# Optimization experiments

Hardware: AMD Instinct MI355X
Metric: run time of the kernel (lower is better)

Reference implementation:

```python
import math
import jax, jax.numpy as jnp
from jax import lax

D_MODEL = 1024
BATCH = 32
SEQ = 2048
DEPTH = 1
DEC_BATCH = 32
DEC_SEQ = 16
PAST_LEN = 1024

CHUNK = 64
Q_BLOCK = 128
MIX_WIDTH = D_MODEL
ATTN_WIDTH = MIX_WIDTH // 2
CONV_WIDTH = MIX_WIDTH - ATTN_WIDTH
N_HEADS_A = 4
V_HEAD_DIM = ATTN_WIDTH // N_HEADS_A
QK_HEAD_DIM = V_HEAD_DIM // 2
ROT_DIM = QK_HEAD_DIM // 4
ROPE_THETA = 500000.0
SC_WIDTH = 3
N_MEM = 256
N_HEADS_X = 4
X_HEAD_DIM = D_MODEL // N_HEADS_X
D_FF = 2816
FFN_CONV_WIDTH = 3
EPS = 1e-6
Q_COLS = N_HEADS_A * 2 * QK_HEAD_DIM
K_COLS = N_HEADS_A * 2 * QK_HEAD_DIM
V_COLS = N_HEADS_A * V_HEAD_DIM
IN_PROJ = Q_COLS + K_COLS + V_COLS + 3 * CONV_WIDTH


def lambda_init_fn(layer_idx):
    return 0.8 - 0.6 * math.exp(-0.3 * layer_idx)


def rms_norm(x, g):
    xf = x.astype(jnp.float32)
    y = xf * lax.rsqrt(jnp.mean(xf * xf, axis=-1, keepdims=True) + EPS)
    return (y * g.astype(jnp.float32)).astype(x.dtype)


def rope_partial(t, pos):
    half = ROT_DIM // 2
    inv = 1.0 / (ROPE_THETA ** (jnp.arange(half, dtype=jnp.float32) * 2.0 / ROT_DIM))
    ang = pos.astype(jnp.float32)[:, None] * inv[None, :]
    cos = jnp.cos(ang)[None, :, None, None, :]
    sin = jnp.sin(ang)[None, :, None, None, :]
    tr = t[..., :ROT_DIM].astype(jnp.float32)
    x1, x2 = tr[..., :half], tr[..., half:]
    rot = jnp.concatenate([x1 * cos - x2 * sin, x2 * cos + x1 * sin], axis=-1).astype(t.dtype)
    return jnp.concatenate([rot, t[..., ROT_DIM:]], axis=-1)


def causal_dwconv(u, state, w):
    k_w = w.shape[0]
    t_len = u.shape[1]
    full = jnp.concatenate([state.astype(u.dtype), u], axis=1)
    y = w[0] * full[:, 0:t_len]
    for j in range(1, k_w):
        y = y + w[j] * full[:, j:j + t_len]
    return y, full[:, -(k_w - 1):]


def diff_lambda(lq1, lk1, lq2, lk2, lam_init):
    f = jnp.float32
    return (jnp.exp(jnp.sum(lq1.astype(f) * lk1.astype(f)))
            - jnp.exp(jnp.sum(lq2.astype(f) * lk2.astype(f))) + lam_init)


def diff_combine(s, v, lam):
    p = jax.nn.softmax(s, axis=-1)
    a = p[:, :, 0] - lam * p[:, :, 1]
    return jnp.einsum('bhqk,bkhe->bqhe', a.astype(v.dtype), v)


def diff_attn_prompt(q, k, v, lam):
    b, s_len = q.shape[0], q.shape[1]
    nblk = s_len // Q_BLOCK
    scale = QK_HEAD_DIM ** -0.5
    key_chunk = jnp.arange(s_len) // CHUNK
    qb = q.reshape(b, nblk, Q_BLOCK, N_HEADS_A, 2, QK_HEAD_DIM).swapaxes(0, 1)

    def block(args):
        q_blk, i = args
        s = jnp.einsum('bqhmd,bkhmd->bhmqk', q_blk, k,
                       preferred_element_type=jnp.float32) * scale
        q_chunk = (i * Q_BLOCK + jnp.arange(Q_BLOCK)) // CHUNK
        mask = q_chunk[:, None] >= key_chunk[None, :]
        s = jnp.where(mask, s, -jnp.inf)
        return diff_combine(s, v, lam)

    out = lax.map(block, (qb, jnp.arange(nblk)))
    return out.swapaxes(0, 1).reshape(b, s_len, N_HEADS_A, V_HEAD_DIM)


def diff_attn_sample(q, k_all, v_all, lam):
    scale = QK_HEAD_DIM ** -0.5
    s = jnp.einsum('bqhmd,bkhmd->bhmqk', q, k_all,
                   preferred_element_type=jnp.float32) * scale
    return diff_combine(s, v_all, lam)


def mem_kv(mem, g_mem, w_xk, w_xv):
    b, n = mem.shape[0], mem.shape[1]
    m = rms_norm(mem, g_mem)
    mk = (m @ w_xk).reshape(b, n, N_HEADS_X, X_HEAD_DIM)
    mv = (m @ w_xv).reshape(b, n, N_HEADS_X, X_HEAD_DIM)
    return mk, mv


def layer(x, pos, past_k, past_v, sc_state, ffn_state, mem_k, mem_v, lam_init,
          g_mix, w_in, lq1, lk1, lq2, lk2, g_sub, w_sc, w_out,
          g_x, w_xq, w_xo, g_ffn, w_up, w_gate, w_ffconv, w_down):
    b, t_len = x.shape[0], x.shape[1]
    h = rms_norm(x, g_mix)
    proj = h @ w_in
    c1 = Q_COLS
    c2 = c1 + K_COLS
    c3 = c2 + V_COLS
    c4 = c3 + CONV_WIDTH
    c5 = c4 + CONV_WIDTH
    q, k, v, bg, cg, xh = jnp.split(proj, [c1, c2, c3, c4, c5], axis=-1)
    q = rope_partial(q.reshape(b, t_len, N_HEADS_A, 2, QK_HEAD_DIM), pos)
    k = rope_partial(k.reshape(b, t_len, N_HEADS_A, 2, QK_HEAD_DIM), pos)
    v = v.reshape(b, t_len, N_HEADS_A, V_HEAD_DIM)
    lam = diff_lambda(lq1, lk1, lq2, lk2, lam_init)
    if past_k is None:
        o = diff_attn_prompt(q, k, v, lam)
    else:
        k_all = jnp.concatenate([past_k.astype(k.dtype), k], axis=1)
        v_all = jnp.concatenate([past_v.astype(v.dtype), v], axis=1)
        o = diff_attn_sample(q, k_all, v_all, lam)
    o = (rms_norm(o, g_sub) * (1.0 - lam_init)).reshape(b, t_len, ATTN_WIDTH)
    conv_y, new_sc = causal_dwconv(cg * xh, sc_state, w_sc)
    y_sc = bg * conv_y
    x = x + jnp.concatenate([o, y_sc], axis=-1) @ w_out
    hq = (rms_norm(x, g_x) @ w_xq).reshape(b, t_len, N_HEADS_X, X_HEAD_DIM)
    s = jnp.einsum('bthd,bmhd->bhtm', hq, mem_k.astype(hq.dtype),
                   preferred_element_type=jnp.float32) * (X_HEAD_DIM ** -0.5)
    p = jax.nn.softmax(s, axis=-1)
    xo = jnp.einsum('bhtm,bmhd->bthd', p.astype(x.dtype), mem_v.astype(x.dtype))
    x = x + xo.reshape(b, t_len, D_MODEL) @ w_xo
    hf = rms_norm(x, g_ffn)
    u_c, new_ffn = causal_dwconv(hf @ w_up, ffn_state, w_ffconv)
    x = x + (jax.nn.silu(u_c) * (hf @ w_gate)) @ w_down
    return x, k, v, new_sc, new_ffn


def setup_inputs(seed: int = 0) -> dict:
    key = jax.random.key(seed)
    ks = jax.random.split(key, 40)
    f = jnp.float32

    def nrm(i, shape, scale=1.0):
        return jax.random.normal(ks[i], shape, f) * scale

    def gain(i, n):
        return 1.0 + 0.02 * jax.random.normal(ks[i], (DEPTH, n), f)

    return {
        "x_prompt": nrm(0, (BATCH, SEQ, D_MODEL)),
        "x_sample": nrm(1, (DEC_BATCH, DEC_SEQ, D_MODEL)),
        "cache_attn_k": nrm(2, (DEPTH, DEC_BATCH, PAST_LEN, N_HEADS_A, 2, QK_HEAD_DIM)),
        "cache_attn_v": nrm(3, (DEPTH, DEC_BATCH, PAST_LEN, N_HEADS_A, V_HEAD_DIM)),
        "state_short_conv": nrm(4, (DEPTH, DEC_BATCH, SC_WIDTH - 1, CONV_WIDTH)),
        "state_ffn_conv": nrm(5, (DEPTH, DEC_BATCH, FFN_CONV_WIDTH - 1, D_FF)),
        "cache_mem_k": nrm(6, (DEPTH, DEC_BATCH, N_MEM, N_HEADS_X, X_HEAD_DIM)),
        "cache_mem_v": nrm(7, (DEPTH, DEC_BATCH, N_MEM, N_HEADS_X, X_HEAD_DIM)),
        "mem_prompt": nrm(8, (BATCH, N_MEM, D_MODEL)),
        "g_mix": gain(9, D_MODEL),
        "w_in": nrm(10, (DEPTH, D_MODEL, IN_PROJ), D_MODEL ** -0.5),
        "lam_q1": nrm(11, (DEPTH, QK_HEAD_DIM), 0.1),
        "lam_k1": nrm(12, (DEPTH, QK_HEAD_DIM), 0.1),
        "lam_q2": nrm(13, (DEPTH, QK_HEAD_DIM), 0.1),
        "lam_k2": nrm(14, (DEPTH, QK_HEAD_DIM), 0.1),
        "g_sub": gain(15, V_HEAD_DIM),
        "w_sc": nrm(16, (DEPTH, SC_WIDTH, CONV_WIDTH), SC_WIDTH ** -0.5),
        "w_out": nrm(17, (DEPTH, MIX_WIDTH, D_MODEL), MIX_WIDTH ** -0.5),
        "g_mem": gain(18, D_MODEL),
        "g_x": gain(19, D_MODEL),
        "w_xq": nrm(20, (DEPTH, D_MODEL, D_MODEL), D_MODEL ** -0.5),
        "w_xk": nrm(21, (DEPTH, D_MODEL, D_MODEL), D_MODEL ** -0.5),
        "w_xv": nrm(22, (DEPTH, D_MODEL, D_MODEL), D_MODEL ** -0.5),
        "w_xo": nrm(23, (DEPTH, D_MODEL, D_MODEL), D_MODEL ** -0.5),
        "g_ffn": gain(24, D_MODEL),
        "w_up": nrm(25, (DEPTH, D_MODEL, D_FF), D_MODEL ** -0.5),
        "w_gate": nrm(26, (DEPTH, D_MODEL, D_FF), D_MODEL ** -0.5),
        "w_ffconv": nrm(27, (DEPTH, FFN_CONV_WIDTH, D_FF), FFN_CONV_WIDTH ** -0.5),
        "w_down": nrm(28, (DEPTH, D_FF, D_MODEL), D_FF ** -0.5),
        "g_final": 1.0 + 0.02 * jax.random.normal(ks[29], (D_MODEL,), f),
    }


def reference(x_prompt, x_sample, cache_attn_k, cache_attn_v, state_short_conv, state_ffn_conv,
              cache_mem_k, cache_mem_v, mem_prompt,
              g_mix, w_in, lam_q1, lam_k1, lam_q2, lam_k2, g_sub, w_sc, w_out,
              g_mem, g_x, w_xq, w_xk, w_xv, w_xo, g_ffn, w_up, w_gate, w_ffconv, w_down,
              g_final):
    b_p, s_len = x_prompt.shape[0], x_prompt.shape[1]
    b_s, t_len = x_sample.shape[0], x_sample.shape[1]
    past_len = cache_attn_k.shape[2]
    pos_p = jnp.arange(s_len, dtype=jnp.int32)
    pos_s = past_len + jnp.arange(t_len, dtype=jnp.int32)

    hp, hs = x_prompt, x_sample
    kp_l, vp_l, scp_l, ffp_l, mkp_l, mvp_l = [], [], [], [], [], []
    ks_l, vs_l, scs_l, ffs_l = [], [], [], []
    for l in range(DEPTH):
        lam_init = lambda_init_fn(l)
        shared = (g_mix[l], w_in[l], lam_q1[l], lam_k1[l], lam_q2[l], lam_k2[l], g_sub[l],
                  w_sc[l], w_out[l], g_x[l], w_xq[l], w_xo[l], g_ffn[l], w_up[l], w_gate[l],
                  w_ffconv[l], w_down[l])
        mk_p, mv_p = mem_kv(mem_prompt, g_mem[l], w_xk[l], w_xv[l])
        sc0 = jnp.zeros((b_p, SC_WIDTH - 1, CONV_WIDTH), hp.dtype)
        ff0 = jnp.zeros((b_p, FFN_CONV_WIDTH - 1, D_FF), hp.dtype)
        hp, k_p, v_p, sc_p, ff_p = layer(hp, pos_p, None, None, sc0, ff0, mk_p, mv_p,
                                         lam_init, *shared)
        kp_l.append(k_p); vp_l.append(v_p); scp_l.append(sc_p); ffp_l.append(ff_p)
        mkp_l.append(mk_p); mvp_l.append(mv_p)
        hs, k_s, v_s, sc_s, ff_s = layer(hs, pos_s, cache_attn_k[l], cache_attn_v[l],
                                         state_short_conv[l], state_ffn_conv[l],
                                         cache_mem_k[l], cache_mem_v[l], lam_init, *shared)
        ks_l.append(k_s); vs_l.append(v_s); scs_l.append(sc_s); ffs_l.append(ff_s)

    y_prompt = rms_norm(hp, g_final)
    y_sample = rms_norm(hs, g_final)
    return (y_prompt, y_sample,
            jnp.stack(kp_l), jnp.stack(vp_l), jnp.stack(scp_l), jnp.stack(ffp_l),
            jnp.stack(mkp_l), jnp.stack(mvp_l),
            jnp.stack(ks_l), jnp.stack(vs_l), jnp.stack(scs_l), jnp.stack(ffs_l))
```

## Files before the change

kernel.hip:

```cpp
#include <hip/hip_runtime.h>
#include <hip/hip_cooperative_groups.h>
#include <cstdio>
#include <cstdint>
namespace cg = cooperative_groups;

#define LAS __attribute__((address_space(3)))
typedef unsigned short bf16_t;
typedef short bf16x8 __attribute__((ext_vector_type(8)));
typedef short s16x4 __attribute__((ext_vector_type(4)));
typedef float f32x4 __attribute__((ext_vector_type(4)));
typedef float f32x2 __attribute__((ext_vector_type(2)));
typedef float f32x16 __attribute__((ext_vector_type(16)));
typedef unsigned u32x4 __attribute__((ext_vector_type(4)));
typedef unsigned u32x2 __attribute__((ext_vector_type(2)));

constexpr int DM = 1024, NB = 32, SEQ = 2048, DECT = 16, PAST = 1024;
constexpr int MP = NB * SEQ, MS = NB * DECT, RT = MP + MS;
constexpr int NTILE_P = MP / 256, NTILE = RT / 256;
constexpr int NH = 4, QKD = 64, VD = 128, NMEM = 256, XD = 256, DFF = 2816, INP = 3072, CW = 512;
constexpr int MMEM = NB * NMEM;
constexpr float EPS = 1e-6f;
constexpr float LAM_INIT = 0.2f;
constexpr int P1W = 2560;

// ... 136 lines not shown
__device__ __forceinline__ f32x4 oth4(const f32x4 v, int odd) { f32x4 r; r[0] = other16(v[0], odd); r[1] = other16(v[1], odd); r[2] = other16(v[2], odd); r[3] = other16(v[3], odd); return r; }
__device__ __forceinline__ void store8_f32(float* p  , const f32x4 v0, const f32x4 v1, int fq) {
    f32x4 x, y;
#pragma unroll
    for (int j = 0; j < 4; ++j) { auto r = __builtin_amdgcn_permlane16_swap(__float_as_uint(v0[j]), __float_as_uint(v1[j]), false, false); x[j] = __uint_as_float(r[0]); y[j] = __uint_as_float(r[1]); }
    float* q = p + 16 * (fq >> 1) + 4 * (fq & 1);
    __builtin_nontemporal_store(x, (f32x4*)q); __builtin_nontemporal_store(y, (f32x4*)(q + 8));
}
struct PreNone {};
struct Pre8 { float v[8]; };
__device__ __forceinline__ Pre8 load8rows(const float* __restrict__ p, int row0) {
    Pre8 r;
#pragma unroll
    for (int i = 0; i < 8; ++i) r.v[i] = p[row0 + (i >> 2) * 128 + (i & 3) * 16];
    return r;
}
__device__ __forceinline__ void rope_cs(int pos, int n, f32x4& c, f32x4& s) {
    const float fp = (float)pos;
    const f32x4 k = n == 0 ? (f32x4){1.5915494309e-01f, 3.0863763405e-02f, 5.9851857127e-03f, 1.1606636412e-03f} : (f32x4){2.2507907904e-04f, 4.3647952793e-05f, 8.4643308082e-06f, 1.6414262628e-06f};
#pragma unroll
    for (int j = 0; j < 4; ++j) { const float r = __builtin_amdgcn_fractf(fp * k[j]); c[j] = __builtin_amdgcn_cosf(r); s[j] = __builtin_amdgcn_sinf(r); }
}

struct EpiInProj {
    static constexpr bool PERM = true, EARLY = true;
    typedef Pre8 Pre;
    const float* ssq;
    bf16_t* p1;
    float* out;
    __device__ __forceinline__ Pre prefetch(const Unit& u, int wr, int wc, int fr, int fq) const { return load8rows(ssq, u.pm * 256 + wr * 64 + fr); }
    __device__ __forceinline__ void operator()(Acc& acc, const Unit& u, const Pre& pre, int wr, int wc, int fr, int fq) const {
        const int pn = u.pn, row0 = u.pm * 256 + wr * 64 + fr;
        const int cl = 32 * wc + 8 * fq;
#pragma unroll
        for (int ai = 0; ai < 2; ++ai)
#pragma unroll
            for (int m = 0; m < 4; ++m) {
                const int row = row0 + ai * 128 + m * 16;
                const float rs = rsqrtf(pre.v[ai * 4 + m] * (1.0f / DM) + EPS);
                bf16_t* prow = p1 + (size_t)row * P1W;
                if (pn < 4) {
                    f32x4 c0, c1, s0, s1; const int pos = row_pos(row);
                    if ((wc & 1) == 0) { rope_cs(pos, 0, c0, s0); rope_cs(pos, 1, c1, s1); }
                    float* orow = (pn >= 2) ? (row < MP ? out + O_KP + (size_t)row * 512 : out + O_KS + (size_t)(row - MP) * 512) : nullptr;
#pragma unroll
                    for (int bj = 0; bj < 2; ++bj) {
                        f32x4 v0 = acc[ai][bj][m][0] * rs, v1 = acc[ai][bj][m][1] * rs;
                        if ((wc & 1) == 0) {
                            const f32x4 o0 = oth4(v0, fq & 1), o1 = oth4(v1, fq & 1);
                            if (fq == 0) { v0 = v0 * c0 - o0 * s0; v1 = v1 * c1 - o1 * s1; }
                            else if (fq == 1) { v0 = v0 * c0 + o0 * s0; v1 = v1 * c1 + o1 * s1; }
                        }
                        const int c = (pn & 1) * 256 + bj * 128 + cl;
                        if (pn >= 2 && u.pm >= NTILE_P) store8_f32(orow + c - 8 * fq, v0, v1, fq);
                        *(u32x4*)(prow + (pn >> 1) * 512 + c) = pack8(v0, v1);
                    }
                } else if (pn < 6) {
                    float* orow = row < MP ? out + O_VP + (size_t)row * 512 : out + O_VS + (size_t)(row - MP) * 512;
#pragma unroll
                    for (int bj = 0; bj < 2; ++bj) {
                        const f32x4 v0 = acc[ai][bj][m][0] * rs, v1 = acc[ai][bj][m][1] * rs;
                        const int c = (pn & 1) * 256 + bj * 128 + cl;
                        if (u.pm >= NTILE_P) store8_f32(orow + c - 8 * fq, v0, v1, fq);
                        *(u32x4*)(prow + 1024 + c) = pack8(v0, v1);
                    }
                } else if (pn < 8) {
#pragma unroll
                    for (int bj = 0; bj < 2; ++bj) {
                        const f32x4 v0 = acc[ai][bj][m][0] * rs, v1 = acc[ai][bj][m][1] * rs;
                        const int c = (pn & 1) * 256 + bj * 128 + cl;
                        *(u32x4*)(prow + 1536 + c) = pack8(v0, v1);
                    }
                } else {
                    const float rs2 = rs * rs;
                    const f32x4 v0 = acc[ai][0][m][0] * acc[ai][1][m][0] * rs2, v1 = acc[ai][0][m][1] * acc[ai][1][m][1] * rs2;
                    const int c = (pn - 8) * 128 + cl;
                    *(u32x4*)(prow + 2048 + c) = pack8(v0, v1);
                    if (row < MP) { const int t = row & (SEQ - 1); if (t >= SEQ - 2) { float* o = out + O_SCP + ((size_t)(row >> 11) * 2 + (t - (SEQ - 2))) * CW + c; *(f32x4*)o = v0; *(f32x4*)(o + 4) = v1; } }
                    else { const int t = (row - MP) & (DECT - 1); if (t >= DECT - 2) { float* o = out + O_SCS + ((size_t)((row - MP) >> 4) * 2 + (t - (DECT - 2))) * CW + c; *(f32x4*)o = v0; *(f32x4*)(o + 4) = v1; } }
                }
            }
    }
};

struct EpiMemKV {
    static constexpr bool PERM = true, EARLY = true;
    typedef Pre8 Pre;
    const float* ssq; bf16_t* mk; bf16_t* mv; float* out;
    __device__ __forceinline__ Pre prefetch(const Unit& u, int wr, int wc, int fr, int fq) const { return load8rows(ssq, u.pm * 256 + wr * 64 + fr); }
    __device__ __forceinline__ void operator()(Acc& acc, const Unit& u, const Pre& pre, int wr, int wc, int fr, int fq) const {
        const int pn = u.pn, row0 = u.pm * 256 + wr * 64 + fr, cl = 32 * wc + 8 * fq;
        float* ob = out + (pn < 4 ? O_MK : O_MV); bf16_t* bb = pn < 4 ? mk : mv;
#pragma unroll
        for (int ai = 0; ai < 2; ++ai)
#pragma unroll
            for (int m = 0; m < 4; ++m) {
                const int row = row0 + ai * 128 + m * 16;
                const float rs = rsqrtf(pre.v[ai * 4 + m] * (1.0f / DM) + EPS);
#pragma unroll
                for (int bj = 0; bj < 2; ++bj) {
                    const f32x4 v0 = acc[ai][bj][m][0] * rs, v1 = acc[ai][bj][m][1] * rs;
                    const int c = (pn & 3) * 256 + bj * 128 + cl;
                    *(u32x4*)(bb + (size_t)row * DM + c) = pack8(v0, v1);
                }
            }
    }
};

struct EpiResidual {
    static constexpr bool PERM = true, EARLY = false;
    typedef PreNone Pre;
    bf16_t* XB; float* ssp;
    __device__ __forceinline__ Pre prefetch(const Unit&, int, int, int, int) const { return Pre{}; }
    __device__ __forceinline__ void operator()(Acc& acc, const Unit& u, const Pre&, int wr, int wc, int fr, int fq) const {
        const int row0 = u.pm * 256 + wr * 64 + fr, col0 = u.pn * 256 + wc * 32 + 8 * fq;
        bf16_t* xb = XB + (size_t)row0 * DM + col0;
        u32x4 old[8][2];
#pragma unroll
        for (int g = 0; g < 8; ++g)
#pragma unroll
            for (int bj = 0; bj < 2; ++bj) old[g][bj] = *(const u32x4*)(xb + (size_t)((g >> 2) * 128 + (g & 3) * 16) * DM + bj * 128);
#pragma unroll
        for (int g = 0; g < 8; ++g) {
            const int ai = g >> 2, m = g & 3, row = row0 + ai * 128 + m * 16; float ss = 0.f;
#pragma unroll
            for (int bj = 0; bj < 2; ++bj) {
                const u32x4 o = old[g][bj]; f32x4 v0, v1;
                v0[0] = __uint_as_float(o.x << 16) + acc[ai][bj][m][0][0]; v0[1] = __uint_as_float(o.x & 0xffff0000u) + acc[ai][bj][m][0][1]; v0[2] = __uint_as_float(o.y << 16) + acc[ai][bj][m][0][2]; v0[3] = __uint_as_float(o.y & 0xffff0000u) + acc[ai][bj][m][0][3];
                v1[0] = __uint_as_float(o.z << 16) + acc[ai][bj][m][1][0]; v1[1] = __uint_as_float(o.z & 0xffff0000u) + acc[ai][bj][m][1][1]; v1[2] = __uint_as_float(o.w << 16) + acc[ai][bj][m][1][2]; v1[3] = __uint_as_float(o.w & 0xffff0000u) + acc[ai][bj][m][1][3];
                ss += ((v0[0] * v0[0] + v0[1] * v0[1]) + (v0[2] * v0[2] + v0[3] * v0[3])) + ((v1[0] * v1[0] + v1[1] * v1[1]) + (v1[2] * v1[2] + v1[3] * v1[3]));
                *(u32x4*)(xb + (size_t)(ai * 128 + m * 16) * DM + bj * 128) = pack8(v0, v1);
            }
            ss = xor32_sum(xor16_sum(ss));
            if (fq == 0) ssp[(size_t)row * 16 + u.pn * 4 + wc] = ss;
        }
    }
};
struct EpiResidualOut {
    static constexpr bool PERM = false, EARLY = false;
    typedef PreNone Pre;
    const bf16_t* XB; float* X; float* ssp;
    __device__ __forceinline__ Pre prefetch(const Unit&, int, int, int, int) const { return Pre{}; }
    __device__ __forceinline__ void operator()(Acc& acc, const Unit& u, const Pre&, int wr, int wc, int fr, int fq) const {
        const int row0 = u.pm * 256 + wr * 64 + fr, col0 = u.pn * 256 + wc * 32 + 4 * fq;
        const bf16_t* xb = XB + (size_t)row0 * DM + col0;
        u32x2 old[8][2][2];
#pragma unroll
        for (int g = 0; g < 8; ++g)
#pragma unroll
            for (int bj = 0; bj < 2; ++bj)
#pragma unroll
                for (int n = 0; n < 2; ++n) old[g][bj][n] = *(const u32x2*)(xb + (size_t)((g >> 2) * 128 + (g & 3) * 16) * DM + bj * 128 + n * 16);
#pragma unroll
        for (int g = 0; g < 8; ++g) {
            const int ai = g >> 2, m = g & 3, row = row0 + ai * 128 + m * 16; float* xrow = X + (size_t)row * DM + col0; float ss = 0.f;
// ... 92 lines not shown
#pragma unroll
            for (int m = 0; m < 4; ++m) {
                const int row = row0 + ai * 128 + m * 16; const f32x4 l4 = *(const f32x4*)(lp + (size_t)row * 16 + u.pn * 4);
                const float rl = 1.0f / ((l4[0] + l4[1]) + (l4[2] + l4[3]));
#pragma unroll
                for (int bj = 0; bj < 2; ++bj) *(u32x4*)(O + (size_t)row * DM + col0 + bj * 128) = pack8(acc[ai][bj][m][0] * rl, acc[ai][bj][m][1] * rl);
            }
    }
};
struct EpiUpGate {
    static constexpr bool PERM = true, EARLY = false;
    typedef Pre8 Pre;
    const float* rs; const float* wconv;
    const float* state;
    bf16_t* H; float* out;
    float* uh; float* u01; float* g01;
    LAS float* tail;
    __device__ __forceinline__ Pre prefetch(const Unit& u, int wr, int wc, int fr, int fq) const { return load8rows(rs, u.pm * 256 + wr * 64 + fr); }
    __device__ __forceinline__ void operator()(Acc& acc, const Unit& u, const Pre& pre, int wr, int wc, int fr, int fq) const {
        const int pm = u.pm, pn = u.pn, row0 = pm * 256 + wr * 64 + fr, cl = 32 * wc + 8 * fq, gc = pn * 128 + cl;
        const bool sample = pm >= NTILE_P;
        const f32x4 w00 = *(const f32x4*)(wconv + gc), w01 = *(const f32x4*)(wconv + gc + 4), w10 = *(const f32x4*)(wconv + DFF + gc), w11 = *(const f32x4*)(wconv + DFF + gc + 4),
                    w20 = *(const f32x4*)(wconv + 2 * DFF + gc), w21 = *(const f32x4*)(wconv + 2 * DFF + gc + 4);
#pragma unroll
        for (int ai = 0; ai < 2; ++ai)
#pragma unroll
            for (int m = 0; m < 4; ++m) {
                const int g = ai * 8 + wr * 4 + m; const float r = pre.v[ai * 4 + m];
#pragma unroll
                for (int bj = 0; bj < 2; ++bj)
#pragma unroll
                    for (int n = 0; n < 2; ++n) acc[ai][bj][m][n] *= r;
                if (fr >= 14) {
                    LAS float* t = tail + (g * 2 + (fr - 14)) * 128 + cl; *(LAS f32x4*)t = acc[ai][0][m][0]; *(LAS f32x4*)(t + 4) = acc[ai][0][m][1];
                    if (sample) { float* o = out + O_FFS + ((size_t)((pm - NTILE_P) * 16 + g) * 2 + (fr - 14)) * DFF + gc; *(f32x4*)o = acc[ai][0][m][0]; *(f32x4*)(o + 4) = acc[ai][0][m][1]; }
                    else if (g == 15) {
                        float* o = uh + ((size_t)pm * 2 + (fr - 14)) * DFF + gc; *(f32x4*)o = acc[ai][0][m][0]; *(f32x4*)(o + 4) = acc[ai][0][m][1];
                        if ((pm & 7) == 7) { float* q = out + O_FFP + ((size_t)(pm >> 3) * 2 + (fr - 14)) * DFF + gc; *(f32x4*)q = acc[ai][0][m][0]; *(f32x4*)(q + 4) = acc[ai][0][m][1]; }
                    }
                }
                if (!sample && g == 0 && fr < 2) {
                    float* o = u01 + ((size_t)pm * 2 + fr) * DFF + gc; *(f32x4*)o = acc[ai][0][m][0]; *(f32x4*)(o + 4) = acc[ai][0][m][1];
                    float* q = g01 + ((size_t)pm * 2 + fr) * DFF + gc; *(f32x4*)q = acc[ai][1][m][0]; *(f32x4*)(q + 4) = acc[ai][1][m][1];
                }
            }
        EPI_BAR();
#pragma unroll
        for (int ai = 0; ai < 2; ++ai)
#pragma unroll
            for (int m = 0; m < 4; ++m) {
                const int row = row0 + ai * 128 + m * 16, g = ai * 8 + wr * 4 + m;
                f32x4 h1[2] = {(f32x4){0.f, 0.f, 0.f, 0.f}, (f32x4){0.f, 0.f, 0.f, 0.f}}, h2[2] = {(f32x4){0.f, 0.f, 0.f, 0.f}, (f32x4){0.f, 0.f, 0.f, 0.f}};
                if (fr < 2) {
                    if (sample) { const float* s = state + (size_t)((pm - NTILE_P) * 16 + g) * 2 * DFF + gc; h2[0] = *(const f32x4*)(s + fr * DFF); h2[1] = *(const f32x4*)(s + fr * DFF + 4); h1[0] = *(const f32x4*)(s + DFF); h1[1] = *(const f32x4*)(s + DFF + 4); }
                    else if (g > 0) { const LAS float* t = tail + ((g - 1) * 2) * 128 + cl; h2[0] = *(const LAS f32x4*)(t + fr * 128); h2[1] = *(const LAS f32x4*)(t + fr * 128 + 4); h1[0] = *(const LAS f32x4*)(t + 128); h1[1] = *(const LAS f32x4*)(t + 132); }
                }
                f32x4 hv[2];
#pragma unroll
                for (int n = 0; n < 2; ++n) {
                    const f32x4 uc = acc[ai][0][m][n]; f32x4 p1, p2;
#pragma unroll
                    for (int j = 0; j < 4; ++j) {
                        p1[j] = __int_as_float(__builtin_amdgcn_update_dpp(__float_as_int(h1[n][j]), __float_as_int(uc[j]), 0x111, 0xf, 0xf, false));
                        p2[j] = __int_as_float(__builtin_amdgcn_update_dpp(__float_as_int(h2[n][j]), __float_as_int(uc[j]), 0x112, 0xf, 0xf, false)); }
                    const f32x4 y = (n == 0 ? w00 : w01) * p2 + (n == 0 ? w10 : w11) * p1 + (n == 0 ? w20 : w21) * uc;
                    const f32x4 t = y * (-1.4426950408889634f); f32x4 d;
#pragma unroll
                    for (int j = 0; j < 4; ++j) d[j] = __builtin_amdgcn_exp2f(t[j]);
                    d = d + 1.0f;
#pragma unroll
                    for (int j = 0; j < 4; ++j) d[j] = __builtin_amdgcn_rcpf(d[j]);
                    hv[n] = (y * d) * acc[ai][1][m][n];
                }
                *(u32x4*)(H + (size_t)row * DFF + gc) = pack8(hv[0], hv[1]);
            }
        EPI_BAR();
    }
};
struct EpiPartialF32 {
    static constexpr bool PERM = false, EARLY = false;
    typedef PreNone Pre;
    float* S;
    __device__ __forceinline__ Pre prefetch(const Unit&, int, int, int, int) const { return Pre{}; }
    __device__ __forceinline__ void operator()(Acc& acc, const Unit& u, const Pre&, int wr, int wc, int fr, int fq) const {
        const int kh = u.pn >> 4, pn = u.pn & 15, row0 = (u.pm - NTILE_P) * 256 + wr * 64 + fr, col0 = pn * 256 + wc * 32 + 4 * fq;
        float* b = S + (size_t)kh * MS * DM + (size_t)row0 * DM + col0;
#pragma unroll
        for (int ai = 0; ai < 2; ++ai)
#pragma unroll
            for (int m = 0; m < 4; ++m)
#pragma unroll
                for (int bj = 0; bj < 2; ++bj)
#pragma unroll
                    for (int n = 0; n < 2; ++n) *(f32x4*)(b + (size_t)(ai * 128 + m * 16) * DM + bj * 128 + n * 16) = acc[ai][bj][m][n];
    }
};
}
namespace dattn {
constexpr int NW = 8, QBLK = 32, KVBLK = 64;
constexpr float SCALE = 0.125f, THR = 8.f;
constexpr int SHM_V = KVBLK * 128 * 2, SHM_K = KVBLK * 128 * 2, SHM_ATTN = 2 * SHM_V + 2 * SHM_K + NW * 64 * 4;
#define KSWZ(row, colB) ((row) * 256 + ((colB) ^ (((row) & 7) << 4)))
#define SBAR() __builtin_amdgcn_sched_barrier(0)
__device__ __forceinline__ int crow(int r, int hi) { return (r & 3) + 8 * (r >> 2) + 4 * hi; }
__device__ __forceinline__ void partialSM(f32x16& p0, f32x16& p1, float& m_reg, float& mn, float& alpha) {
  constexpr float C = SCALE * 1.4426950408889634f;
  float pmax = p0[0];
#pragma unroll
  for (int r = 1; r < 16; ++r) pmax = fmaxf(pmax, p0[r]);
#pragma unroll
  for (int r = 0; r < 16; ++r) pmax = fmaxf(pmax, p1[r]);
  { auto rr = __builtin_amdgcn_permlane32_swap(__float_as_uint(pmax), __float_as_uint(pmax), false, false);
    pmax = fmaxf(__uint_as_float(rr[0]), __uint_as_float(rr[1])); }
  if (__builtin_expect(__all(pmax - m_reg <= THR / SCALE), 1)) { mn = m_reg; alpha = 1.f; }
  else { mn = fmaxf(m_reg, pmax); alpha = __builtin_amdgcn_exp2f((m_reg - mn) * C); m_reg = mn; }
  const float mnC = -mn * C;
#pragma unroll
  for (int r = 0; r < 16; ++r) p0[r] = fmaf(p0[r], C, mnC);
// ... 214 lines not shown
  __syncthreads();
  { const int key = tid >> 1, qh = tid & 1; const float* kp = mk + (((size_t)b * NMEM + key) * NH + h) * 256;
    float a[8] = {0.f, 0.f, 0.f, 0.f, 0.f, 0.f, 0.f, 0.f};
#pragma unroll 4
    for (int d = 0; d < 256; d += 4) { const f32x4 kv = *(const f32x4*)(kp + d);
#pragma unroll
      for (int r = 0; r < 8; ++r) { const f32x4 qv = *(const f32x4*)(q + (qh * 8 + r) * 256 + d); a[r] += (kv[0] * qv[0] + kv[1] * qv[1]) + (kv[2] * qv[2] + kv[3] * qv[3]); } }
#pragma unroll
    for (int r = 0; r < 8; ++r) S[(qh * 8 + r) * 256 + key] = a[r] * 0.0625f; }
  __syncthreads();
  for (int rr = 0; rr < 2; ++rr) { const int row = wid * 2 + rr; float* s = S + row * 256;
    float v[4]; float mx = -3.0e38f;
#pragma unroll
    for (int i = 0; i < 4; ++i) { v[i] = s[lane + 64 * i]; mx = fmaxf(mx, v[i]); } mx = wave_max(mx);
    float sum = 0.f;
#pragma unroll
    for (int i = 0; i < 4; ++i) { v[i] = __expf(v[i] - mx); sum += v[i]; } sum = wave_sum(sum); const float rl = 1.0f / sum;
#pragma unroll
    for (int i = 0; i < 4; ++i) s[lane + 64 * i] = v[i] * rl; }
  __syncthreads();
  { const int r = tid >> 5, dg = tid & 31; const float* vp = mv + ((size_t)b * NMEM * NH + h) * 256 + dg * 8; f32x4 o0 = {0.f, 0.f, 0.f, 0.f}, o1 = {0.f, 0.f, 0.f, 0.f};
    for (int key = 0; key < NMEM; ++key) { const float p = S[r * 256 + key]; const f32x4 a = *(const f32x4*)(vp + (size_t)key * NH * 256), c = *(const f32x4*)(vp + (size_t)key * NH * 256 + 4); o0 += a * p; o1 += c * p; }
    *(u32x4*)(XO + (size_t)(MP + b * DECT + r) * DM + h * 256 + dg * 8) = epi::pack8(o0, o1); }
  __syncthreads();
}

__device__ __forceinline__ void shortconv_item(int item, const bf16_t* __restrict__ p1, const float* __restrict__ wsc, const float* __restrict__ state, bf16_t* __restrict__ A2) {
  const int cgp = item & 63, chunk = item >> 6, c = cgp * 8, r0 = chunk * 64;
  float w0[8], w1[8], w2[8], um2[8], um1[8];
#pragma unroll
  for (int j = 0; j < 8; ++j) { w0[j] = wsc[c + j]; w1[j] = wsc[CW + c + j]; w2[j] = wsc[2 * CW + c + j]; um2[j] = 0.f; um1[j] = 0.f; }
  const bool sample = r0 >= MP;
  if (!sample && (r0 & (SEQ - 1)) != 0) {
    const u32x4 a = *(const u32x4*)(p1 + (size_t)(r0 - 2) * P1W + 2048 + c), bq = *(const u32x4*)(p1 + (size_t)(r0 - 1) * P1W + 2048 + c);
#pragma unroll
    for (int j = 0; j < 4; ++j) { um2[2 * j] = __uint_as_float(a[j] << 16); um2[2 * j + 1] = __uint_as_float(a[j] & 0xffff0000u); um1[2 * j] = __uint_as_float(bq[j] << 16); um1[2 * j + 1] = __uint_as_float(bq[j] & 0xffff0000u); }
  }
  for (int r = 0; r < 64; ++r) {
    const int row = r0 + r;
    if (sample && ((row - MP) & (DECT - 1)) == 0) { const float* s = state + (size_t)((row - MP) >> 4) * 2 * CW + c;
#pragma unroll
      for (int j = 0; j < 8; ++j) { um2[j] = s[j]; um1[j] = s[CW + j]; } }
    const u32x4 uu = *(const u32x4*)(p1 + (size_t)row * P1W + 2048 + c), gg = *(const u32x4*)(p1 + (size_t)row * P1W + 1536 + c);
    float y[8];
#pragma unroll
    for (int j = 0; j < 4; ++j) {
      const float u0 = __uint_as_float(uu[j] << 16), u1 = __uint_as_float(uu[j] & 0xffff0000u), g0 = __uint_as_float(gg[j] << 16), g1 = __uint_as_float(gg[j] & 0xffff0000u);
      y[2 * j] = g0 * (w0[2 * j] * um2[2 * j] + w1[2 * j] * um1[2 * j] + w2[2 * j] * u0); y[2 * j + 1] = g1 * (w0[2 * j + 1] * um2[2 * j + 1] + w1[2 * j + 1] * um1[2 * j + 1] + w2[2 * j + 1] * u1);
      um2[2 * j] = um1[2 * j]; um2[2 * j + 1] = um1[2 * j + 1]; um1[2 * j] = u0; um1[2 * j + 1] = u1; }
    u32x4 w; w.x = cvt_pk_bf16(y[0], y[1]); w.y = cvt_pk_bf16(y[2], y[3]); w.z = cvt_pk_bf16(y[4], y[5]); w.w = cvt_pk_bf16(y[6], y[7]);
    *(u32x4*)(A2 + (size_t)row * DM + 512 + c) = w;
  }
}

__device__ __forceinline__ void expand8(const bf16_t* __restrict__ src, float* __restrict__ dst) {
  const u32x4 a = __builtin_nontemporal_load((const u32x4*)src);
  const f32x4 lo = {__uint_as_float(a.x << 16), __uint_as_float(a.x & 0xffff0000u), __uint_as_float(a.y << 16), __uint_as_float(a.y & 0xffff0000u)};
  const f32x4 hi = {__uint_as_float(a.z << 16), __uint_as_float(a.z & 0xffff0000u), __uint_as_float(a.w << 16), __uint_as_float(a.w & 0xffff0000u)};
  __builtin_nontemporal_store(lo, (f32x4*)dst); __builtin_nontemporal_store(hi, (f32x4*)dst + 1);
}
__device__ __forceinline__ void expand_outputs(int gt, int GT, const bf16_t* __restrict__ p1, const bf16_t* __restrict__ mk, const bf16_t* __restrict__ mv, float* __restrict__ out) {
  constexpr long NKV = (long)MP * 64, NM = (long)MMEM * 128;
  for (long it = gt; it < 2 * NKV + 2 * NM; it += GT) {
    if (it < NKV) { const long r = it >> 6; const int c = (int)(it & 63) * 8; expand8(p1 + r * P1W + 512 + c, out + O_KP + r * 512 + c); }
    else if (it < 2 * NKV) { const long j = it - NKV, r = j >> 6; const int c = (int)(j & 63) * 8; expand8(p1 + r * P1W + 1024 + c, out + O_VP + r * 512 + c); }
    else if (it < 2 * NKV + NM) { const long j = it - 2 * NKV; expand8(mk + j * 8, out + O_MK + j * 8); }
    else { const long j = it - 2 * NKV - NM; expand8(mv + j * 8, out + O_MV + j * 8); }
  }
}
__device__ __forceinline__ void transpose_item(int item, const bf16_t* __restrict__ src, bf16_t* __restrict__ dst, LAS bf16_t* scr, int lane) {
  const int bi = item >> 4, bj = item & 15, r0 = bi * 64, c0 = bj * 64;
  for (int i = 0; i < 64; ++i) scr[i * 66 + lane] = src[(size_t)(r0 + i) * DM + c0 + lane];
  asm volatile("s_waitcnt lgkmcnt(0)" ::: "memory");
  for (int i = 0; i < 64; ++i) dst[(size_t)(c0 + i) * MMEM + r0 + lane] = scr[lane * 66 + i];
  asm volatile("s_waitcnt lgkmcnt(0)" ::: "memory");
}
}
constexpr size_t MiB = 1u << 20;
constexpr size_t WS_SSQ0 = 1 * MiB, WS_SSQM = WS_SSQ0 + 288 * 1024, WS_RS1 = WS_SSQ0 + 320 * 1024, WS_RS2 = WS_SSQ0 + 640 * 1024;
constexpr size_t WS_SSP1 = 2 * MiB, WS_SSP2 = 7 * MiB, WS_SSP3 = 12 * MiB, WS_L4 = 17 * MiB;
constexpr size_t WS_UH = 22 * MiB, WS_U01 = 28 * MiB, WS_G01 = 34 * MiB;
constexpr size_t WS_WIN = 40 * MiB, WS_WOUT = 46 * MiB, WS_WXQ = 48 * MiB, WS_WXKV = 50 * MiB, WS_WXO = 54 * MiB, WS_WUG = 56 * MiB, WS_WDN = 67 * MiB;
constexpr size_t WS_MN = 74 * MiB, WS_MK = 90 * MiB, WS_MV = 106 * MiB, WS_MVT = 122 * MiB;
constexpr size_t WS_XA = 138 * MiB;
constexpr size_t WS_P1 = 268 * MiB;
constexpr size_t WS_A2 = 591 * MiB;
constexpr size_t WS_SPART = WS_MN;
constexpr size_t WS_HQ = WS_P1, WS_P = WS_P1 + 129 * MiB, WS_H = WS_P1;
constexpr size_t WS_END = 720 * MiB;
static_assert(WS_XA + (size_t)RT * DM * 2 <= WS_P1 && WS_P1 + (size_t)RT * P1W * 2 <= WS_A2 && WS_A2 + (size_t)RT * DM * 2 <= WS_END && WS_H + (size_t)RT * DFF * 2 <= WS_END, "ws map");
static_assert(WS_WDN + (size_t)DM * DFF * 2 <= WS_MN && WS_WUG + (size_t)2 * DFF * DM * 2 <= WS_WDN && WS_G01 + (size_t)NTILE_P * 2 * DFF * 4 <= WS_WIN && WS_L4 + (size_t)RT * 16 <= WS_UH && WS_RS2 + (size_t)RT * 4 <= WS_SSP1, "ws map 2");

constexpr int RING_BYTES = 131072, XTRA_OFF = RING_BYTES, BARST_OFF = XTRA_OFF + 20480, LDS_BYTES = 155648;

struct SchedGrid {
    const char* A; const char* B; size_t a_tile, b_tile; int nM, nN, nwg, G, c;
    __device__ __forceinline__ void init(const void* A_, size_t a_tile_, const void* B_, size_t b_tile_, int nM_, int nN_, int G_, int c_) { A = (const char*)A_; B = (const char*)B_; a_tile = a_tile_; b_tile = b_tile_; nM = nM_; nN = nN_; nwg = nM * nN; G = G_; c = c_; }
    __device__ __forceinline__ bool next(int i, pg8::Unit& u) const {
        const long L = (long)i * G + c; if (L >= nwg) return false;
        int wgid = (int)L; { const int q = nwg / 8, r = nwg % 8, xcd = wgid % 8, off = wgid / 8; wgid = (xcd < r ? xcd * (q + 1) : r * (q + 1) + (xcd - r) * q) + off; }
        const int nig = 8 * nN, gid = wgid / nig, fm = gid * 8, gsz = (nM - fm) < 8 ? (nM - fm) : 8;
        u.pm = fm + ((wgid % nig) % gsz); u.pn = (wgid % nig) / gsz; u.A = A + (size_t)u.pm * a_tile; u.B = B + (size_t)u.pn * b_tile; return true;
    }
};
struct SchedX {
    const char* A; const char* B; int G, c; bool pv;
    __device__ __forceinline__ bool next(int i, pg8::Unit& u) const {
        const long L = (long)i * G + c; if (L >= 4 * NTILE_P) return false;
        const int h = (int)(L >> 8), idx = (int)(L & 255), pm = (idx & 7) * 32 + (idx >> 3), b = pm >> 3;
        u.pm = pm; u.pn = h; u.A = A + ((size_t)pm * 256 * DM + h * 256) * 2;
        u.B = pv ? B + ((size_t)h * 256 * MMEM + b * 256) * 2 : B + ((size_t)b * 256 * DM + h * 256) * 2; return true;
    }
};

struct SchedSplitK {
    const char* A; const char* B; int G, c;
    __device__ __forceinline__ bool next(int i, pg8::Unit& u) const {
        const long L = (long)i * G + c; if (L >= 16) return false;
        const int t = (int)(L >> 3), pn = (int)(L >> 1) & 3, kh = (int)L & 1;
        u.pm = NTILE_P + t; u.pn = pn | (kh << 4);
        u.A = A + ((size_t)(NTILE_P + t) * 256 * DFF + kh * (DFF / 2)) * 2; u.B = B + ((size_t)pn * 256 * DFF + kh * (DFF / 2)) * 2; return true;
    }
// ... 106 lines not shown
#define GRID_BAR() do { PHASE_ARGS(); xcd_barrier((unsigned*)ws, bst); } while (0)

    {
        PHASE_ARGS();
        LAS float* scr = (LAS float*)(lds + wave * 16384);
        constexpr int I_IN = 16 * 96, I_SQ = 16 * 32, I_FF = 16 * 88, I_DN = 44 * 32;
        constexpr int NITEMS = I_IN + 5 * I_SQ + 2 * I_FF + I_DN;
        for (int it = gw; it < NITEMS; it += NGW) {
            int r = it;
            if (r < I_IN) { const int kb = r / 96, nb = r % 96, nd = nb * 32; int ns = nd;
                if (nd >= 2048) { const int T = (nd - 2048) >> 8, w = (nd - 2048) & 255; ns = (w < 128) ? 2048 + 128 * T + w : 2560 + 128 * T + (w - 128); }
                p0_transpose_item(IN(10), INP, DM, kb, ns, WSB(WS_WIN), nd, IN(9), scr, lane); continue; } r -= I_IN;
            if (r < I_SQ) { p0_transpose_item(IN(17), DM, DM, r / 32, (r % 32) * 32, WSB(WS_WOUT), (r % 32) * 32, nullptr, scr, lane); continue; } r -= I_SQ;
            if (r < I_SQ) { p0_transpose_item(IN(20), DM, DM, r / 32, (r % 32) * 32, WSB(WS_WXQ), (r % 32) * 32, IN(19), scr, lane); continue; } r -= I_SQ;
            if (r < I_SQ) { p0_transpose_item(IN(21), DM, DM, r / 32, (r % 32) * 32, WSB(WS_WXKV), (r % 32) * 32, IN(18), scr, lane); continue; } r -= I_SQ;
            if (r < I_SQ) { p0_transpose_item(IN(22), DM, DM, r / 32, (r % 32) * 32, WSB(WS_WXKV), 1024 + (r % 32) * 32, IN(18), scr, lane); continue; } r -= I_SQ;
            if (r < I_SQ) { p0_transpose_item(IN(23), DM, DM, r / 32, (r % 32) * 32, WSB(WS_WXO), (r % 32) * 32, nullptr, scr, lane); continue; } r -= I_SQ;
            if (r < I_FF) { const int kb = r / 88, nb = r % 88; p0_transpose_item(IN(25), DFF, DM, kb, nb * 32, WSB(WS_WUG), 256 * (nb >> 2) + (nb & 3) * 32, IN(24), scr, lane); continue; } r -= I_FF;
            if (r < I_FF) { const int kb = r / 88, nb = r % 88; p0_transpose_item(IN(26), DFF, DM, kb, nb * 32, WSB(WS_WUG), 256 * (nb >> 2) + 128 + (nb & 3) * 32, IN(24), scr, lane); continue; } r -= I_FF;
            p0_transpose_item(IN(28), DM, DFF, r / 32, (r % 32) * 32, WSB(WS_WDN), (r % 32) * 32, nullptr, scr, lane);
        }
        for (int m = 2 * gw; m < RT + MMEM; m += 2 * NGW) {
            const float* src; bf16_t* dst; float* sq;
            if (m < MP) { src = IN(0) + (size_t)m * DM; dst = WSB(WS_XA) + (size_t)m * DM; sq = WSF(WS_SSQ0) + m; }
            else if (m < RT) { src = IN(1) + (size_t)(m - MP) * DM; dst = WSB(WS_XA) + (size_t)m * DM; sq = WSF(WS_SSQ0) + m; }
            else { src = IN(8) + (size_t)(m - RT) * DM; dst = WSB(WS_MN) + (size_t)(m - RT) * DM; sq = WSF(WS_SSQM) + (m - RT); }
            rows2_to_bf16(src, src + DM, dst, dst + DM, sq, sq + 1, lane);
        }
    }
    GRID_BAR();

    {
        PHASE_ARGS();
        pg8::Gemm g{DM, DM, DM};
        { SchedGrid S; S.init(WSB(WS_XA), (size_t)256 * DM * 2, WSB(WS_WIN), (size_t)256 * DM * 2, NTILE, INP / 256, G, bx);
          epi::EpiInProj E{WSF(WS_SSQ0), WSB(WS_P1), out};
          pg8::gemm_phase(lds, g, S, E); }
        { SchedGrid S; S.init(WSB(WS_MN), (size_t)256 * DM * 2, WSB(WS_WXKV), (size_t)256 * DM * 2, MMEM / 256, 8, G, bx);
          epi::EpiMemKV E{WSF(WS_SSQM), WSB(WS_MK), WSB(WS_MV), out};
          pg8::gemm_phase(lds, g, S, E); }
    }
    GRID_BAR();

    {
        PHASE_ARGS();
        float lam;
        { const float a1 = wave_sum(IN(11)[lane] * IN(12)[lane]), a2 = wave_sum(IN(13)[lane] * IN(14)[lane]); lam = __expf(a1) - __expf(a2) + LAM_INIT; }
        for (long L = bx; L < 2048; L += G) {
            const int s = (int)(L >> 8), cc = (int)(L & 255), cv = (cc & 7) * 32 + (cc >> 3), bh = cv >> 1, par = cv & 1, p = 2 * (s >> 1) + par, qb = (s & 1) ? 15 - p : p;
            dattn::unit(bh >> 2, bh & 3, qb, WSB(WS_P1), WSB(WS_A2), lam, IN(15), (LAS char*)lds);
        }
        for (int L = bx; L < 256; L += G) misc::sample_attn_unit(L >> 3, (L >> 1) & 3, L & 1, WSB(WS_P1), IN(2), IN(3), out + O_KS, out + O_VS, WSB(WS_A2), lam, IN(15), (char*)lds_raw);
        for (int it = (vcu * 512 + tid); it < 64 * (RT / 64); it += G * 512) misc::shortconv_item(it, WSB(WS_P1), IN(16), IN(4), WSB(WS_A2));
        misc::expand_outputs(vcu * 512 + tid, G * 512, WSB(WS_P1), WSB(WS_MK), WSB(WS_MV), out);
        __syncthreads();
        { LAS bf16_t* scr = (LAS bf16_t*)(lds + wave * 16384); for (int it = gw; it < 2048; it += NGW) misc::transpose_item(it, WSB(WS_MV), WSB(WS_MVT), scr, lane); }
    }
    GRID_BAR();

    {
        PHASE_ARGS();
        pg8::Gemm g{DM, DM, DM}; SchedGrid S; S.init(WSB(WS_A2), (size_t)256 * DM * 2, WSB(WS_WOUT), (size_t)256 * DM * 2, NTILE, 4, G, bx);
        epi::EpiResidual E{WSB(WS_XA), WSF(WS_SSP1)};
        pg8::gemm_phase(lds, g, S, E);
    }
    GRID_BAR();
    {
        PHASE_ARGS();
        for (int r = bx * 512 + tid; r < RT; r += G * 512) WSF(WS_RS1)[r] = epi::rstd16(WSF(WS_SSP1), r);
    }
    GRID_BAR();
    {
        PHASE_ARGS();
        pg8::Gemm g{DM, DM, DM}; SchedGrid S; S.init(WSB(WS_XA), (size_t)256 * DM * 2, WSB(WS_WXQ), (size_t)256 * DM * 2, NTILE, 4, G, bx);
        epi::EpiScaleBf16 E{WSF(WS_RS1), WSB(WS_HQ), DM};
        pg8::gemm_phase(lds, g, S, E);
    }
    GRID_BAR();
    {
        PHASE_ARGS();
        pg8::Gemm g{DM, DM, 256}; SchedX S{(const char*)WSB(WS_HQ), (const char*)WSB(WS_MK), G, bx, false};
        epi::EpiXScores E{WSB(WS_P), WSF(WS_L4), (LAS float*)(lds + XTRA_OFF)};
        pg8::gemm_phase(lds, g, S, E);
    }
    GRID_BAR();
    {
        PHASE_ARGS();
        pg8::Gemm g{DM, MMEM, 256}; SchedX S{(const char*)WSB(WS_P), (const char*)WSB(WS_MVT), G, bx, true};
        epi::EpiXPV E{WSF(WS_L4), WSB(WS_HQ)};
        pg8::gemm_phase(lds, g, S, E);
        __syncthreads();
        for (int L = G - 1 - bx; L < NB * NH; L += G) misc::sample_xattn_unit(L >> 2, L & 3, WSB(WS_HQ), IN(6), IN(7), WSB(WS_HQ), (char*)lds_raw);
    }
    GRID_BAR();
    {
        PHASE_ARGS();
        pg8::Gemm g{DM, DM, DM}; SchedGrid S; S.init(WSB(WS_HQ), (size_t)256 * DM * 2, WSB(WS_WXO), (size_t)256 * DM * 2, NTILE, 4, G, bx);
        epi::EpiResidual E{WSB(WS_XA), WSF(WS_SSP2)};
        pg8::gemm_phase(lds, g, S, E);
    }
    GRID_BAR();
    {
        PHASE_ARGS();
        for (int r = bx * 512 + tid; r < RT; r += G * 512) WSF(WS_RS2)[r] = epi::rstd16(WSF(WS_SSP2), r);
    }
    GRID_BAR();
    {
// ... 84 lines not shown
```

Baseline: 3.000 ms.

## Write fp32 K/V and memory-KV outputs directly from GEMM epilogues; fuse FFN conv via DPP FMA

```diff
diff --git a/kernel.hip b/kernel.hip
--- a/kernel.hip
+++ b/kernel.hip
@@ -212,7 +212,7 @@
                             else if (fq == 1) { v0 = v0 * c0 + o0 * s0; v1 = v1 * c1 + o1 * s1; }
                         }
                         const int c = (pn & 1) * 256 + bj * 128 + cl;
-                        if (pn >= 2 && u.pm >= NTILE_P) store8_f32(orow + c - 8 * fq, v0, v1, fq);
+                        if (pn >= 2) store8_f32(orow + c - 8 * fq, v0, v1, fq);
                         *(u32x4*)(prow + (pn >> 1) * 512 + c) = pack8(v0, v1);
                     }
                 } else if (pn < 6) {
@@ -221,7 +221,7 @@
                     for (int bj = 0; bj < 2; ++bj) {
                         const f32x4 v0 = acc[ai][bj][m][0] * rs, v1 = acc[ai][bj][m][1] * rs;
                         const int c = (pn & 1) * 256 + bj * 128 + cl;
-                        if (u.pm >= NTILE_P) store8_f32(orow + c - 8 * fq, v0, v1, fq);
+                        store8_f32(orow + c - 8 * fq, v0, v1, fq);
                         *(u32x4*)(prow + 1024 + c) = pack8(v0, v1);
                     }
                 } else if (pn < 8) {
@@ -261,6 +261,7 @@
                 for (int bj = 0; bj < 2; ++bj) {
                     const f32x4 v0 = acc[ai][bj][m][0] * rs, v1 = acc[ai][bj][m][1] * rs;
                     const int c = (pn & 3) * 256 + bj * 128 + cl;
+                    store8_f32(ob + (size_t)row * DM + c - 8 * fq, v0, v1, fq);
                     *(u32x4*)(bb + (size_t)row * DM + c) = pack8(v0, v1);
                 }
             }
@@ -459,18 +460,22 @@
                 const int row = row0 + ai * 128 + m * 16, g = ai * 8 + wr * 4 + m;
                 f32x4 h1[2] = {(f32x4){0.f, 0.f, 0.f, 0.f}, (f32x4){0.f, 0.f, 0.f, 0.f}}, h2[2] = {(f32x4){0.f, 0.f, 0.f, 0.f}, (f32x4){0.f, 0.f, 0.f, 0.f}};
                 if (fr < 2) {
-                    if (sample) { const float* s = state + (size_t)((pm - NTILE_P) * 16 + g) * 2 * DFF + gc; h2[0] = *(const f32x4*)(s + fr * DFF); h2[1] = *(const f32x4*)(s + fr * DFF + 4); h1[0] = *(const f32x4*)(s + DFF); h1[1] = *(const f32x4*)(s + DFF + 4); }
-                    else if (g > 0) { const LAS float* t = tail + ((g - 1) * 2) * 128 + cl; h2[0] = *(const LAS f32x4*)(t + fr * 128); h2[1] = *(const LAS f32x4*)(t + fr * 128 + 4); h1[0] = *(const LAS f32x4*)(t + 128); h1[1] = *(const LAS f32x4*)(t + 132); }
+                    if (sample) { const float* s = state + (size_t)((pm - NTILE_P) * 16 + g) * 2 * DFF + gc; h2[0] = *(const f32x4*)(s + fr * DFF); h2[1] = *(const f32x4*)(s + fr * DFF + 4); if (fr == 0) { h1[0] = *(const f32x4*)(s + DFF); h1[1] = *(const f32x4*)(s + DFF + 4); } }
+                    else if (g > 0) { const LAS float* t = tail + ((g - 1) * 2) * 128 + cl; h2[0] = *(const LAS f32x4*)(t + fr * 128); h2[1] = *(const LAS f32x4*)(t + fr * 128 + 4); if (fr == 0) { h1[0] = *(const LAS f32x4*)(t + 128); h1[1] = *(const LAS f32x4*)(t + 132); } }
                 }
                 f32x4 hv[2];
 #pragma unroll
                 for (int n = 0; n < 2; ++n) {
-                    const f32x4 uc = acc[ai][0][m][n]; f32x4 p1, p2;
+                    const f32x4 uc = acc[ai][0][m][n];
+                    const f32x4 wa = (n == 0 ? w00 : w01), wb = (n == 0 ? w10 : w11), wc2 = (n == 0 ? w20 : w21);
+                    f32x4 y = wa * h2[n] + wb * h1[n];
+                    y = wc2 * uc + y;
 #pragma unroll
                     for (int j = 0; j < 4; ++j) {
-                        p1[j] = __int_as_float(__builtin_amdgcn_update_dpp(__float_as_int(h1[n][j]), __float_as_int(uc[j]), 0x111, 0xf, 0xf, false));
-                        p2[j] = __int_as_float(__builtin_amdgcn_update_dpp(__float_as_int(h2[n][j]), __float_as_int(uc[j]), 0x112, 0xf, 0xf, false)); }
-                    const f32x4 y = (n == 0 ? w00 : w01) * p2 + (n == 0 ? w10 : w11) * p1 + (n == 0 ? w20 : w21) * uc;
+                        float yj = y[j];
+                        asm volatile("v_fmac_f32_dpp %0, %1, %2 row_shr:1 row_mask:0xf bank_mask:0xf bound_ctrl:0\n\tv_fmac_f32_dpp %0, %1, %3 row_shr:2 row_mask:0xf bank_mask:0xf bound_ctrl:0"
+                                     : "+v"(yj) : "v"(uc[j]), "v"(wb[j]), "v"(wa[j]));
+                        y[j] = yj; }
                     const f32x4 t = y * (-1.4426950408889634f); f32x4 d;
 #pragma unroll
                     for (int j = 0; j < 4; ++j) d[j] = __builtin_amdgcn_exp2f(t[j]);
@@ -791,22 +796,6 @@
     *(u32x4*)(A2 + (size_t)row * DM + 512 + c) = w;
   }
 }
-
-__device__ __forceinline__ void expand8(const bf16_t* __restrict__ src, float* __restrict__ dst) {
-  const u32x4 a = __builtin_nontemporal_load((const u32x4*)src);
-  const f32x4 lo = {__uint_as_float(a.x << 16), __uint_as_float(a.x & 0xffff0000u), __uint_as_float(a.y << 16), __uint_as_float(a.y & 0xffff0000u)};
-  const f32x4 hi = {__uint_as_float(a.z << 16), __uint_as_float(a.z & 0xffff0000u), __uint_as_float(a.w << 16), __uint_as_float(a.w & 0xffff0000u)};
-  __builtin_nontemporal_store(lo, (f32x4*)dst); __builtin_nontemporal_store(hi, (f32x4*)dst + 1);
-}
-__device__ __forceinline__ void expand_outputs(int gt, int GT, const bf16_t* __restrict__ p1, const bf16_t* __restrict__ mk, const bf16_t* __restrict__ mv, float* __restrict__ out) {
-  constexpr long NKV = (long)MP * 64, NM = (long)MMEM * 128;
-  for (long it = gt; it < 2 * NKV + 2 * NM; it += GT) {
-    if (it < NKV) { const long r = it >> 6; const int c = (int)(it & 63) * 8; expand8(p1 + r * P1W + 512 + c, out + O_KP + r * 512 + c); }
-    else if (it < 2 * NKV) { const long j = it - NKV, r = j >> 6; const int c = (int)(j & 63) * 8; expand8(p1 + r * P1W + 1024 + c, out + O_VP + r * 512 + c); }
-    else if (it < 2 * NKV + NM) { const long j = it - 2 * NKV; expand8(mk + j * 8, out + O_MK + j * 8); }
-    else { const long j = it - 2 * NKV - NM; expand8(mv + j * 8, out + O_MV + j * 8); }
-  }
-}
 __device__ __forceinline__ void transpose_item(int item, const bf16_t* __restrict__ src, bf16_t* __restrict__ dst, LAS bf16_t* scr, int lane) {
   const int bi = item >> 4, bj = item & 15, r0 = bi * 64, c0 = bj * 64;
   for (int i = 0; i < 64; ++i) scr[i * 66 + lane] = src[(size_t)(r0 + i) * DM + c0 + lane];
@@ -1019,7 +1008,6 @@
         }
         for (int L = bx; L < 256; L += G) misc::sample_attn_unit(L >> 3, (L >> 1) & 3, L & 1, WSB(WS_P1), IN(2), IN(3), out + O_KS, out + O_VS, WSB(WS_A2), lam, IN(15), (char*)lds_raw);
         for (int it = (vcu * 512 + tid); it < 64 * (RT / 64); it += G * 512) misc::shortconv_item(it, WSB(WS_P1), IN(16), IN(4), WSB(WS_A2));
-        misc::expand_outputs(vcu * 512 + tid, G * 512, WSB(WS_P1), WSB(WS_MK), WSB(WS_MV), out);
         __syncthreads();
         { LAS bf16_t* scr = (LAS bf16_t*)(lds + wave * 16384); for (int it = gw; it < 2048; it += NGW) misc::transpose_item(it, WSB(WS_MV), WSB(WS_MVT), scr, lane); }
     }
```

New measurement: 2.959 ms (median of 2 runs). Within noise of the previous version (-1.4%).
